# Performance work log

Measured on AMD Instinct MI355X. Metric: run time of the kernel, lower is better.

Reference implementation:

```python
"""Two-layer interleaved hybrid decoder trunk (causal).

Layer i uses token mixer (i mod 2):
  mixer A (even layers): sliding-window grouped-query attention, window 128, with
    learned per-head attention sinks, evaluated on banded 128-query blocks that
    read their own block plus the previous key block.
  mixer B (odd layers): differential attention; two causal softmax maps per head,
    A1 - lambda * A2 weights the values, per-head RMSNorm, scaled by (1 - lambda_init).
 Both mixers use ALiBi linear distance penalties -m_h * (t - s) with geometric slopes.
Every layer is followed by a gated MLP whose up-projection output passes through a
causal depthwise convolution (width 3) before the GELU gate. Sandwich RMSNorm wraps
every sub-layer; the post-norm output is added to the residual.

Input  x: (BATCH, SEQ, D_MODEL) float32.  Output: (BATCH, SEQ, D_MODEL).
"""
import math
import jax, jax.numpy as jnp
from jax import lax

D_MODEL = 1024
BATCH = 8
SEQ = 4096
DEPTH = 2

N_MIXERS = 2
EPS = 1e-6
BLOCK = 128
SWA_HEADS = 16
SWA_KV_HEADS = 2
SWA_HEAD_DIM = 64
WINDOW = 128
SWA_GROUP = SWA_HEADS // SWA_KV_HEADS
SWA_QKV_DIM = (SWA_HEADS + 2 * SWA_KV_HEADS) * SWA_HEAD_DIM
DIFF_HEADS = 8
DIFF_HEAD_DIM = 64
DIFF_QKV_DIM = 3 * DIFF_HEADS * 2 * DIFF_HEAD_DIM
D_FF = 2816
CONV_WIDTH = 3

N_A_LAYERS = (DEPTH + 1) // 2
N_B_LAYERS = DEPTH // 2


def rmsnorm(x, g):
    xf = x.astype(jnp.float32)
    y = xf * lax.rsqrt(jnp.mean(xf * xf, axis=-1, keepdims=True) + EPS)
    return (y * g.astype(jnp.float32)).astype(x.dtype)


def alibi_slopes(n_heads):
    return jnp.exp2(-8.0 * (jnp.arange(n_heads, dtype=jnp.float32) + 1.0) / n_heads)


def diff_lambda_init(layer_idx):
    return 0.8 - 0.6 * math.exp(-0.3 * layer_idx)


def sliding_window_attention(h, w_qkv, sinks, w_o):
    B, S, _ = h.shape
    nb = S // BLOCK
    qkv = h @ w_qkv
    q, k, v = jnp.split(qkv, [SWA_HEADS * SWA_HEAD_DIM,
                              (SWA_HEADS + SWA_KV_HEADS) * SWA_HEAD_DIM], axis=-1)
    q = q.reshape(B, nb, BLOCK, SWA_KV_HEADS, SWA_GROUP, SWA_HEAD_DIM)
    k = k.reshape(B, nb, BLOCK, SWA_KV_HEADS, SWA_HEAD_DIM)
    v = v.reshape(B, nb, BLOCK, SWA_KV_HEADS, SWA_HEAD_DIM)

    def with_prev(t):
        prev = jnp.pad(t[:, :-1], ((0, 0), (1, 0), (0, 0), (0, 0), (0, 0)))
        return jnp.concatenate([prev, t], axis=2)

    kb, vb = with_prev(k), with_prev(v)
    scale = SWA_HEAD_DIM ** -0.5
    scores = jnp.einsum('bnqkgd,bnskd->bnkgqs', q, kb).astype(jnp.float32) * scale
    qi = jnp.arange(BLOCK)[:, None]
    kj = jnp.arange(2 * BLOCK)[None, :]
    dist = qi + BLOCK - kj
    kpos = jnp.arange(nb)[:, None, None] * BLOCK - BLOCK + kj[None]
    valid = (dist >= 0)[None] & (dist < WINDOW)[None] & (kpos >= 0)
    slopes = alibi_slopes(SWA_HEADS).reshape(SWA_KV_HEADS, SWA_GROUP)
    bias = -slopes[:, :, None, None] * dist.astype(jnp.float32)
    scores = jnp.where(valid[None, :, None, None], scores + bias[None, None], -jnp.inf)
    sink = sinks.astype(jnp.float32).reshape(SWA_KV_HEADS, SWA_GROUP)[None, None, :, :, None, None]
    sink = jnp.broadcast_to(sink, scores.shape[:-1] + (1,))
    probs = jax.nn.softmax(jnp.concatenate([scores, sink], axis=-1), axis=-1)[..., :-1]
    out = jnp.einsum('bnkgqs,bnskd->bnqkgd', probs.astype(vb.dtype), vb)
    return out.reshape(B, S, SWA_HEADS * SWA_HEAD_DIM) @ w_o


def differential_attention(h, w_qkv, lam_q1, lam_k1, lam_q2, lam_k2, subln_g, w_o, lambda_init):
    B, S, _ = h.shape
    H, d = DIFF_HEADS, DIFF_HEAD_DIM
    nqb = S // BLOCK
    qkv = h @ w_qkv
    q, k, v = jnp.split(qkv, 3, axis=-1)
    q = q.reshape(B, S, H, 2, d)
    k = k.reshape(B, S, H, 2, d)
    v = v.reshape(B, S, H, 2 * d)
    lam = (jnp.exp(jnp.sum(lam_q1.astype(jnp.float32) * lam_k1.astype(jnp.float32)))
           - jnp.exp(jnp.sum(lam_q2.astype(jnp.float32) * lam_k2.astype(jnp.float32)))
           + lambda_init)
    slopes = alibi_slopes(H)[:, None, None, None]
    scale = d ** -0.5
    kpos = jnp.arange(S)
    qb = jnp.moveaxis(q.reshape(B, nqb, BLOCK, H, 2, d), 1, 0)

    def query_block(args):
        q_blk, n = args
        s = jnp.einsum('bqhcd,bshcd->bhcqs', q_blk, k).astype(jnp.float32) * scale
        qpos = n * BLOCK + jnp.arange(BLOCK)
        dist = (qpos[:, None] - kpos[None, :])
        s = jnp.where(dist >= 0, s - slopes * dist.astype(jnp.float32), -jnp.inf)
        p = jax.nn.softmax(s, axis=-1)
        a = p[:, :, 0] - lam * p[:, :, 1]
        return jnp.einsum('bhqs,bshe->bqhe', a.astype(v.dtype), v)

    o = lax.map(query_block, (qb, jnp.arange(nqb)))
    o = jnp.moveaxis(o, 0, 1).reshape(B, S, H, 2 * d)
    o = rmsnorm(o, subln_g) * (1.0 - lambda_init)
    return o.reshape(B, S, H * 2 * d) @ w_o


def conv_ffn(h, w_up, conv_w, conv_b, w_down):
    S = h.shape[1]
    u = h @ w_up
    up = jnp.pad(u, ((0, 0), (CONV_WIDTH - 1, 0), (0, 0)))
    c = conv_b
    for tap in range(CONV_WIDTH):
        c = c + conv_w[tap] * up[:, tap:tap + S]
    g, val = jnp.split(c, 2, axis=-1)
    return (jax.nn.gelu(g, approximate=True) * val) @ w_down


def setup_inputs(seed: int = 0) -> dict:
    key = jax.random.key(seed)
    ks = jax.random.split(key, 24)
    f32 = jnp.float32

    def nrm(k, shape, scale):
        return jax.random.normal(k, shape, f32) * scale

    def gain(k, shape):
        return 1.0 + 0.02 * jax.random.normal(k, shape, f32)

    return {
        "x": jax.random.normal(ks[0], (BATCH, SEQ, D_MODEL), f32),
        "mix_pre_g": gain(ks[1], (DEPTH, D_MODEL)),
        "mix_post_g": gain(ks[2], (DEPTH, D_MODEL)),
        "ffn_pre_g": gain(ks[3], (DEPTH, D_MODEL)),
        "ffn_post_g": gain(ks[4], (DEPTH, D_MODEL)),
        "swa_w_qkv": nrm(ks[5], (N_A_LAYERS, D_MODEL, SWA_QKV_DIM), D_MODEL ** -0.5),
        "swa_sinks": nrm(ks[6], (N_A_LAYERS, SWA_HEADS), 1.0),
        "swa_w_o": nrm(ks[7], (N_A_LAYERS, SWA_HEADS * SWA_HEAD_DIM, D_MODEL),
                        (SWA_HEADS * SWA_HEAD_DIM) ** -0.5),
        "diff_w_qkv": nrm(ks[8], (N_B_LAYERS, D_MODEL, DIFF_QKV_DIM), D_MODEL ** -0.5),
        "diff_lam_q1": nrm(ks[9], (N_B_LAYERS, DIFF_HEAD_DIM), 0.1),
        "diff_lam_k1": nrm(ks[10], (N_B_LAYERS, DIFF_HEAD_DIM), 0.1),
        "diff_lam_q2": nrm(ks[11], (N_B_LAYERS, DIFF_HEAD_DIM), 0.1),
        "diff_lam_k2": nrm(ks[12], (N_B_LAYERS, DIFF_HEAD_DIM), 0.1),
        "diff_subln_g": gain(ks[13], (N_B_LAYERS, 2 * DIFF_HEAD_DIM)),
        "diff_w_o": nrm(ks[14], (N_B_LAYERS, DIFF_HEADS * 2 * DIFF_HEAD_DIM, D_MODEL),
                         (DIFF_HEADS * 2 * DIFF_HEAD_DIM) ** -0.5),
        "ffn_w_up": nrm(ks[15], (DEPTH, D_MODEL, 2 * D_FF), D_MODEL ** -0.5),
        "ffn_conv_w": nrm(ks[16], (DEPTH, CONV_WIDTH, 2 * D_FF), CONV_WIDTH ** -0.5),
        "ffn_conv_b": nrm(ks[17], (DEPTH, 2 * D_FF), 0.01),
        "ffn_w_down": nrm(ks[18], (DEPTH, D_FF, D_MODEL), D_FF ** -0.5),
    }


def reference(x, mix_pre_g, mix_post_g, ffn_pre_g, ffn_post_g,
              swa_w_qkv, swa_sinks, swa_w_o,
              diff_w_qkv, diff_lam_q1, diff_lam_k1, diff_lam_q2, diff_lam_k2,
              diff_subln_g, diff_w_o,
              ffn_w_up, ffn_conv_w, ffn_conv_b, ffn_w_down):
    for i in range(DEPTH):
        h = rmsnorm(x, mix_pre_g[i])
        j = i // N_MIXERS
        if i % N_MIXERS == 0:
            m = sliding_window_attention(h, swa_w_qkv[j], swa_sinks[j], swa_w_o[j])
        else:
            m = differential_attention(h, diff_w_qkv[j], diff_lam_q1[j], diff_lam_k1[j],
                                       diff_lam_q2[j], diff_lam_k2[j], diff_subln_g[j],
                                       diff_w_o[j], diff_lambda_init(i))
        x = x + rmsnorm(m, mix_post_g[i])
        h = rmsnorm(x, ffn_pre_g[i])
        f = conv_ffn(h, ffn_w_up[i], ffn_conv_w[i], ffn_conv_b[i], ffn_w_down[i])
        x = x + rmsnorm(f, ffn_post_g[i])
    return x
```

## Files before the change

kernel.hip:

```cpp
#include <hip/hip_runtime.h>
#include <hip/hip_cooperative_groups.h>
#include <cstdio>
#include <cstdint>
namespace cg = cooperative_groups;
namespace pg8 {
#define PG8_LAS __attribute__((address_space(3)))
typedef unsigned short bf16_t;
typedef short bf16x8 __attribute__((ext_vector_type(8)));
typedef float f32x4 __attribute__((ext_vector_type(4)));
typedef unsigned u32x4 __attribute__((ext_vector_type(4)));
constexpr int BM = 256, BK = 64, HALF = 128, HTB = HALF * BK * 2  , STAGE_BYTES = 8 * HTB, NXCD = 8, WGM = 8;

__host__ __device__ __forceinline__ int lds_byte(int r, int c) { const int st = (r >> 4) * 2 + (c >> 5), rr = r & 15, cc = c & 31, ob = rr * 64 + cc * 2; return st * 1024 + (ob ^ (((ob >> 9) & 1) << 5)); }
__host__ __device__ __forceinline__ void stage_rc(int b, int& R, int& C) { const int st = b / 1024, sb = b % 1024, swz = sb ^ (((sb >> 9) & 1) << 5); R = (st >> 1) * 16 + swz / 64; C = (st & 1) * 32 + (swz % 64) / 2; }
__host__ __device__ __forceinline__ int perm32(int rho) { const int n = rho >> 4, i = rho & 15; return 8 * (i >> 2) + 4 * n + (i & 3); }

struct Unit { int pm, pn; };
struct Gemm { const bf16_t* A; const bf16_t* Bt; int M, N, K; };

struct StaticOrder {
    int nM, nN, nwg, G, c;
    __host__ __device__ void init(int M, int N, int G_, int c_) { nM = M / BM; nN = N / BM; nwg = nM * nN; G = G_; c = c_; }
    __host__ __device__ bool next(int i, Unit& u) const {
        const long L = (long)i * G + c; if (L >= nwg) return false;
        int wgid = (int)L; { const int q = nwg / NXCD, r = nwg % NXCD, xcd = wgid % NXCD, off = wgid / NXCD; wgid = (xcd < r ? xcd * (q + 1) : r * (q + 1) + (xcd - r) * q) + off; }
        const int nig = WGM * nN, gid = wgid / nig, fm = gid * WGM, gsz = (nM - fm) < WGM ? (nM - fm) : WGM;
        u.pm = fm + ((wgid % nig) % gsz); u.pn = (wgid % nig) / gsz; return true;
    }
    __device__ __forceinline__ void a_ready(const Unit&) const {}
    __device__ __forceinline__ void done(const Unit&) const {}
};

__device__ __forceinline__ unsigned cvt_pk_bf16(float lo, float hi) { unsigned r; asm volatile("v_cvt_pk_bf16_f32 %0, %1, %2" : "=v"(r) : "v"(lo), "v"(hi)); return r; }
typedef float f32x2 __attribute__((ext_vector_type(2)));
__device__ __forceinline__ f32x2 gelu_pk(f32x2 v) {
    const f32x2 av = __builtin_elementwise_abs(v), d = av * 0.2316418882f + 1.0f;
    f32x2 t; t.x = __builtin_amdgcn_rcpf(d.x); t.y = __builtin_amdgcn_rcpf(d.y);
    f32x2 q = t * 0.5307027145f + (-0.7265760135f); q = q * t + 0.7107068705f; q = q * t + (-0.142248368f); q = q * t + 0.127414796f; q = q * t;
    const f32x2 s = (v * v) * (-0.72134752044f);
    f32x2 e; e.x = __builtin_amdgcn_exp2f(s.x); e.y = __builtin_amdgcn_exp2f(s.y);
    const f32x2 m = v * (q * e), r = v - m;
    f32x2 o; o.x = v.x < 0.f ? m.x : r.x; o.y = v.y < 0.f ? m.y : r.y; return o;
}

template <int ACT  > struct EpiBf16 {
    static constexpr bool PERM = true, AFTER_DRAIN = false; static_assert(ACT == 0 || ACT == 1, "EpiBf16: ACT is 0 (none) or 1 (gelu_pk)");
    bf16_t* O; int ldc; const float* bias; int split_cols; size_t split_stride; float scale0;
    __device__ __forceinline__ void operator()(const f32x4 (&acc)[2][2][4][2], const Unit& u, int wr, int wc, int fr, int fq) const {
        const int row0 = u.pm * BM + wr * 64 + fr; int colt = u.pn * BM; bf16_t* base = O;
        float sc = 1.f; if (split_cols) { const int t = colt / split_cols; base += (size_t)t * split_stride; colt -= t * split_cols; if (t == 0) sc = scale0; }
        const int col0 = colt + wc * 32 + 8 * fq, bcol0 = u.pn * BM + wc * 32 + 8 * fq;
        f32x4 bv[2][2];
#pragma unroll
        for (int bj = 0; bj < 2; ++bj)
#pragma unroll
            for (int n = 0; n < 2; ++n) bv[bj][n] = bias ? *(const f32x4*)(bias + bcol0 + bj * HALF + 4 * n) : (f32x4){0.f, 0.f, 0.f, 0.f};
#pragma unroll
        for (int ai = 0; ai < 2; ++ai)
#pragma unroll
            for (int m = 0; m < 4; ++m) { bf16_t* rowp = base + (size_t)(row0 + ai * HALF + m * 16) * ldc + col0;
#pragma unroll
                for (int bj = 0; bj < 2; ++bj) { f32x4 v0 = acc[ai][bj][m][0] + bv[bj][0], v1 = acc[ai][bj][m][1] + bv[bj][1];
                    if (ACT == 1) { f32x2 a = gelu_pk((f32x2){v0[0], v0[1]}), b = gelu_pk((f32x2){v0[2], v0[3]}), c = gelu_pk((f32x2){v1[0], v1[1]}), d = gelu_pk((f32x2){v1[2], v1[3]});
                        v0 = (f32x4){a.x, a.y, b.x, b.y}; v1 = (f32x4){c.x, c.y, d.x, d.y}; }
                    v0 = v0 * sc; v1 = v1 * sc; u32x4 w; w.x = cvt_pk_bf16(v0[0], v0[1]); w.y = cvt_pk_bf16(v0[2], v0[3]); w.z = cvt_pk_bf16(v1[0], v1[1]); w.w = cvt_pk_bf16(v1[2], v1[3]);
                    *(u32x4*)(rowp + bj * HALF) = w; } }
    }
};
template <class Epi, class Sched, bool ALIGN_EPI = false, bool SP2 = false>
__device__ __forceinline__ void gemm_phase(PG8_LAS unsigned char* lds, const Gemm g, const Sched& S, const Epi& E) {
    const int tid = threadIdx.x, wid = __builtin_amdgcn_readfirstlane(tid >> 6), lane = tid & 63, wr = wid >> 2, wc = wid & 3, fr = lane & 15, fq = lane >> 4;
    const int K = g.K, nt = K / BK;
    unsigned voffA[2], voffB[2];
#pragma unroll
    for (int i = 0; i < 2; ++i) { int R, C; stage_rc(tid * 16 + i * 8192, R, C); const int Rb = Epi::PERM ? ((R & ~31) + perm32(R & 31)) : R;
        voffA[i] = (unsigned)(R * K + C) * 2u; voffB[i] = (unsigned)(Rb * K + C) * 2u; }
    const size_t kstep = (size_t)(BK * 2);
    const size_t hstep = (size_t)HALF * K * 2;
    const size_t tstep = 2 * hstep;
    const unsigned ldsw = (unsigned)wid * 1024u;
    const int aoff = lds_byte(wr * 64 + fr, fq * 8), boff = lds_byte(wc * 32 + fr, fq * 8);
#define PG8_SA(b, h) (((b) * 2 + (h)) * HTB)
#define PG8_SB(b, h) ((4 + (b) * 2 + (h)) * HTB)
#define PG8_STAGE(bufoff, gbase, voff) do { _Pragma("unroll") for (int _i = 0; _i < 2; ++_i) \
        __builtin_amdgcn_global_load_lds((const unsigned*)((const char*)(gbase) + (voff)[_i]), (PG8_LAS unsigned*)(lds + (bufoff) + ldsw + _i * 8192), 16, 0, 0); } while (0)
#define PG8_LDA(dst, b, h) do { _Pragma("unroll") for (int m = 0; m < 4; ++m) _Pragma("unroll") for (int k = 0; k < 2; ++k) dst[m][k] = *(const PG8_LAS bf16x8*)(lds + PG8_SA(b, h) + aoff + m * 2048 + k * 1024); } while (0)
#define PG8_LDB(dst, b, h) do { _Pragma("unroll") for (int n = 0; n < 2; ++n) _Pragma("unroll") for (int k = 0; k < 2; ++k) dst[n][k] = *(const PG8_LAS bf16x8*)(lds + PG8_SB(b, h) + boff + n * 2048 + k * 1024); } while (0)
#define PG8_MMA(ai, bj, At, Bt) do { __builtin_amdgcn_s_setprio(1); _Pragma("unroll") for (int m = 0; m < 4; ++m) _Pragma("unroll") for (int n = 0; n < 2; ++n) _Pragma("unroll") for (int k = 0; k < 2; ++k) \
        acc[ai][bj][m][n] = __builtin_amdgcn_mfma_f32_16x16x32_bf16(Bt[n][k], At[m][k], acc[ai][bj][m][n], 0, 0, 0); __builtin_amdgcn_s_setprio(0); } while (0)
#define PG8_WAIT_V(n) asm volatile("s_waitcnt vmcnt(" #n ")" ::: "memory")
#define PG8_WAIT_L(n) asm volatile("s_waitcnt lgkmcnt(" #n ")" ::: "memory")
#define PG8_BAR __builtin_amdgcn_s_barrier()
#define PG8_SCHED __builtin_amdgcn_sched_barrier(0)
    Unit cur, nxt; int ui = 0;
    if (!S.next(0, cur)) return;
    f32x4 acc[2][2][4][2];
#pragma unroll
    for (int a = 0; a < 2; ++a)
#pragma unroll
        for (int b = 0; b < 2; ++b)
#pragma unroll
            for (int m = 0; m < 4; ++m)
#pragma unroll
                for (int n = 0; n < 2; ++n) acc[a][b][m][n] = (f32x4){0.f, 0.f, 0.f, 0.f};
    bf16x8 At[4][2], B0[2][2], B1[2][2];
    const char* cA = (const char*)g.A + (size_t)cur.pm * tstep; const char* cB = (const char*)g.Bt + (size_t)cur.pn * tstep;
    S.a_ready(cur);
    if constexpr (SP2) {
        PG8_STAGE(PG8_SB(0, 0), cB, voffB); PG8_STAGE(PG8_SB(0, 1), cB + hstep, voffB); PG8_STAGE(PG8_SA(0, 0), cA, voffA); PG8_STAGE(PG8_SA(0, 1), cA + hstep, voffA);
        if (wr == 1) PG8_BAR;
        PG8_WAIT_V(2); PG8_BAR;
        PG8_STAGE(PG8_SB(1, 0), cB + kstep, voffB); PG8_STAGE(PG8_SA(1, 0), cA + kstep, voffA); PG8_STAGE(PG8_SB(1, 1), cB + hstep + kstep, voffB);
        PG8_WAIT_V(6); PG8_BAR;
    } else {
        PG8_STAGE(PG8_SB(0, 0), cB, voffB); PG8_STAGE(PG8_SA(0, 0), cA, voffA); PG8_STAGE(PG8_SB(0, 1), cB + hstep, voffB); PG8_STAGE(PG8_SA(0, 1), cA + hstep, voffA);
        if (wr == 1) PG8_BAR;
        PG8_WAIT_V(4); PG8_BAR;
        PG8_STAGE(PG8_SB(1, 0), cB + kstep, voffB); PG8_STAGE(PG8_SA(1, 0), cA + kstep, voffA); PG8_STAGE(PG8_SB(1, 1), cB + hstep + kstep, voffB);
        PG8_WAIT_V(6); PG8_BAR;
    }
    for (;;) {
        const bool has_next = S.next(ui + 1, nxt);
        const char* nA = has_next ? (const char*)g.A + (size_t)nxt.pm * tstep : cA; const char* nB = has_next ? (const char*)g.Bt + (size_t)nxt.pn * tstep : cB;
        for (int t = 0; t < nt; t += 2) {
            const bool last = (t == nt - 2);
            const char* a1 = cA + (size_t)(t + 1) * kstep;
            const char* a2 = last ? nA : cA + (size_t)(t + 2) * kstep; const char* b2 = last ? nB : cB + (size_t)(t + 2) * kstep;
            const char* a3 = a2 + kstep; const char* b3 = b2 + kstep;
            if (last && has_next) S.a_ready(nxt);
            if constexpr (SP2) {
            PG8_LDB(B0, 0, 0); PG8_LDB(B1, 0, 1); PG8_SCHED; PG8_LDA(At, 0, 0); PG8_STAGE(PG8_SA(1, 1), a1 + hstep, voffA);
            PG8_WAIT_V(8); PG8_WAIT_L(0); PG8_BAR; PG8_MMA(0, 0, At, B0); PG8_MMA(0, 1, At, B1); PG8_BAR; PG8_SCHED;
            PG8_LDA(At, 0, 1); PG8_STAGE(PG8_SB(0, 0), b2, voffB); PG8_STAGE(PG8_SB(0, 1), b2 + hstep, voffB); PG8_STAGE(PG8_SA(0, 0), a2, voffA);
            PG8_WAIT_V(8); PG8_WAIT_L(0); PG8_BAR; PG8_MMA(1, 0, At, B0); PG8_MMA(1, 1, At, B1); PG8_BAR; PG8_SCHED;
            PG8_LDB(B0, 1, 0); PG8_LDB(B1, 1, 1); PG8_SCHED; PG8_LDA(At, 1, 0); PG8_STAGE(PG8_SA(0, 1), a2 + hstep, voffA);
            PG8_WAIT_V(8); PG8_WAIT_L(0); PG8_BAR; PG8_MMA(0, 0, At, B0); PG8_MMA(0, 1, At, B1); PG8_BAR; PG8_SCHED;
            PG8_LDA(At, 1, 1); PG8_STAGE(PG8_SB(1, 0), b3, voffB); PG8_STAGE(PG8_SB(1, 1), b3 + hstep, voffB); PG8_STAGE(PG8_SA(1, 0), a3, voffA);
            PG8_WAIT_V(8); PG8_WAIT_L(0); PG8_BAR; PG8_MMA(1, 0, At, B0); PG8_MMA(1, 1, At, B1); PG8_BAR; PG8_SCHED;
            } else {
            PG8_LDB(B0, 0, 0); PG8_SCHED; PG8_LDA(At, 0, 0); PG8_STAGE(PG8_SA(1, 1), a1 + hstep, voffA);
            PG8_WAIT_L(8); PG8_BAR; PG8_WAIT_L(0); PG8_MMA(0, 0, At, B0); PG8_BAR; PG8_SCHED;
            PG8_LDB(B1, 0, 1); PG8_STAGE(PG8_SB(0, 0), b2, voffB);
            PG8_BAR; PG8_WAIT_L(0); PG8_MMA(0, 1, At, B1); PG8_BAR;
            PG8_LDA(At, 0, 1); PG8_STAGE(PG8_SA(0, 0), a2, voffA);
            PG8_BAR; PG8_WAIT_L(0); PG8_MMA(1, 0, At, B0); PG8_BAR; PG8_SCHED;
            PG8_STAGE(PG8_SB(0, 1), b2 + hstep, voffB);
            PG8_WAIT_V(6); PG8_BAR; PG8_MMA(1, 1, At, B1); PG8_BAR;
            PG8_LDB(B0, 1, 0); PG8_SCHED; PG8_LDA(At, 1, 0); PG8_STAGE(PG8_SA(0, 1), a2 + hstep, voffA);
            PG8_WAIT_L(8); PG8_BAR; PG8_WAIT_L(0); PG8_MMA(0, 0, At, B0); PG8_BAR; PG8_SCHED;
            PG8_LDB(B1, 1, 1); PG8_STAGE(PG8_SB(1, 0), b3, voffB);
            PG8_BAR; PG8_WAIT_L(0); PG8_MMA(0, 1, At, B1); PG8_BAR;
            PG8_LDA(At, 1, 1); PG8_STAGE(PG8_SA(1, 0), a3, voffA);
            PG8_BAR; PG8_WAIT_L(0); PG8_MMA(1, 0, At, B0); PG8_BAR; PG8_SCHED;
            PG8_STAGE(PG8_SB(1, 1), b3 + hstep, voffB);
            PG8_WAIT_V(6); PG8_BAR; PG8_MMA(1, 1, At, B1); PG8_BAR;
            }
        }
        if constexpr (ALIGN_EPI) { if (wr == 0) PG8_BAR; }
        if constexpr (!Epi::AFTER_DRAIN) { E(acc, cur, wr, wc, fr, fq); S.done(cur); }
        if (!has_next) break;
#pragma unroll
        for (int a = 0; a < 2; ++a)
#pragma unroll
            for (int b = 0; b < 2; ++b)
#pragma unroll
                for (int m = 0; m < 4; ++m)
#pragma unroll
                    for (int n = 0; n < 2; ++n) acc[a][b][m][n] = (f32x4){0.f, 0.f, 0.f, 0.f};
        cur = nxt; cA = nA; cB = nB; ++ui;
        if constexpr (ALIGN_EPI) { if (wr == 1) PG8_BAR; }
    }
    PG8_WAIT_V(0);
    if constexpr (!ALIGN_EPI) { if (wr == 0) PG8_BAR; }
    PG8_BAR;
    if constexpr (Epi::AFTER_DRAIN) { E.fused(acc, cur, wr, wc, fr, fq, lds, wid, lane); S.done(cur); }
#undef PG8_SA
#undef PG8_SB
#undef PG8_STAGE
#undef PG8_LDA
#undef PG8_LDB
#undef PG8_MMA
#undef PG8_WAIT_V
#undef PG8_WAIT_L
#undef PG8_BAR
#undef PG8_SCHED
}
}
#ifndef PG8_SP2
#define PG8_SP2 true
#endif
#ifndef PG8_ALIGN
#define PG8_ALIGN true
#endif

constexpr int NB = 8, SEQ = 4096, DM = 1024, MTOK = NB * SEQ;
constexpr int SWA_QKV = 1280, DIFF_QKV = 3072, DFF = 2816, DUP = 2 * DFF;
constexpr float EPS = 1e-6f;
constexpr float LOG2E = 1.4426950408889634f;
constexpr float C2 = 0.125f * LOG2E;
constexpr float LAMBDA_INIT1 = 0.35550906759096926f;

#define LAS __attribute__((address_space(3)))
typedef unsigned short bf16;
typedef float f32x4 __attribute__((ext_vector_type(4)));
typedef float f32x16 __attribute__((ext_vector_type(16)));
typedef short bf16x8 __attribute__((ext_vector_type(8)));
typedef short s16x4 __attribute__((ext_vector_type(4)));
typedef unsigned u32x4 __attribute__((ext_vector_type(4)));
typedef unsigned u32x2 __attribute__((ext_vector_type(2)));

constexpr int NWAVES = 8, NTHREADS = 512;
constexpr int LDS_BYTES = 135168;

constexpr size_t MiB = 1u << 20;
constexpr size_t WS_WQKV0 = 0;
constexpr size_t WS_WO0   = 3 * MiB;
constexpr size_t WS_WQKV1 = 5 * MiB;
constexpr size_t WS_WO1   = 11 * MiB;
constexpr size_t WS_WUP0  = 13 * MiB;
constexpr size_t WS_WUP1  = 24 * MiB;
constexpr size_t WS_WDN0  = 35 * MiB;
constexpr size_t WS_WDN1  = 41 * MiB;
constexpr size_t WS_H     = 48 * MiB;
constexpr size_t WS_QKV   = 112 * MiB;
constexpr size_t WS_AO    = 304 * MiB;
constexpr size_t WS_MO    = 368 * MiB;
constexpr size_t WS_UG    = 112 * MiB;
constexpr size_t WS_UV    = 288 * MiB;
constexpr size_t WS_HALO  = 464 * MiB;
constexpr size_t WS_END   = 488 * MiB;

__device__ __forceinline__ unsigned f2bf(float f) { unsigned u = __builtin_bit_cast(unsigned, f); return (u + 0x7fffu + ((u >> 16) & 1u)) >> 16; }
__device__ __forceinline__ unsigned pk2(float lo, float hi) { return f2bf(lo) | (f2bf(hi) << 16); }
__device__ __forceinline__ float bf2f(unsigned short b) { return __builtin_bit_cast(float, (unsigned)b << 16); }
__device__ __forceinline__ float bflo(unsigned w) { return __builtin_bit_cast(float, w << 16); }
__device__ __forceinline__ float bfhi(unsigned w) { return __builtin_bit_cast(float, w & 0xffff0000u); }
__device__ __forceinline__ float wave_sum(float v) {
#pragma unroll
    for (int o = 1; o < 64; o <<= 1) v += __shfl_xor(v, o);
    return v;
}

struct Args {
    const float* x; const float* mix_pre_g; const float* mix_post_g; const float* ffn_pre_g; const float* ffn_post_g;
    const float* swa_w_qkv; const float* swa_sinks; const float* swa_w_o;
    const float* diff_w_qkv; const float* lq1; const float* lk1; const float* lq2; const float* lk2; const float* subln_g; const float* diff_w_o;
    const float* w_up; const float* conv_w; const float* conv_b; const float* w_down;
    float* out; unsigned char* ws; int ph_lo, ph_hi;
};

__device__ __forceinline__ void transpose_item(const float* W, int K, int N, bf16* WT, LAS float* scr, int item, int lane) {
    const int nblk = N / 32, kb = item / nblk, nb = item % nblk, k0 = 64 * kb, n0 = 32 * nb;
#pragma unroll 8
    for (int i = 0; i < 32; ++i) { const int kk = 2 * i + (lane >> 5); scr[kk * 33 + (lane & 31)] = W[(size_t)(k0 + kk) * N + n0 + (lane & 31)]; }
    asm volatile("s_waitcnt lgkmcnt(0)" ::: "memory");
    const int c = lane & 7;
#pragma unroll
    for (int j = 0; j < 4; ++j) { const int n = (lane >> 3) + 8 * j; const LAS float* s = scr + (8 * c) * 33 + n;
        u32x4 o; o.x = pk2(s[0 * 33], s[1 * 33]); o.y = pk2(s[2 * 33], s[3 * 33]); o.z = pk2(s[4 * 33], s[5 * 33]); o.w = pk2(s[6 * 33], s[7 * 33]);
        *(u32x4*)(WT + (size_t)(n0 + n) * K + k0 + 8 * c) = o; }
    asm volatile("s_waitcnt lgkmcnt(0)" ::: "memory");
}

template <int MODE>
__device__ __forceinline__ void norm_rows(const float* xin, const bf16* mrow, const float* gpost, const float* gnext, float* xout, bf16* hout, int gw, int ngw, int lane) {
    for (int row = gw; row < MTOK; row += ngw) {
        const f32x4* xr = (const f32x4*)(xin + (size_t)row * DM) + lane;
        f32x4 v[4];
#pragma unroll
        for (int j = 0; j < 4; ++j) v[j] = xr[64 * j];
        if (MODE == 1) {
            const u32x2* mr = (const u32x2*)(mrow + (size_t)row * DM) + lane;
            f32x4 mv[4]; float s = 0.f;
#pragma unroll
            for (int j = 0; j < 4; ++j) { const u32x2 w = mr[64 * j]; mv[j] = (f32x4){bflo(w.x), bfhi(w.x), bflo(w.y), bfhi(w.y)};
                s += (mv[j].x * mv[j].x + mv[j].y * mv[j].y) + (mv[j].z * mv[j].z + mv[j].w * mv[j].w); }
            const float rs = 1.0f / sqrtf(wave_sum(s) * (1.f / DM) + EPS);
            f32x4* xo = (f32x4*)(xout + (size_t)row * DM) + lane;
#pragma unroll
            for (int j = 0; j < 4; ++j) { const f32x4 g = ((const f32x4*)gpost)[lane + 64 * j]; v[j] = v[j] + mv[j] * rs * g; xo[64 * j] = v[j]; }
        }
        if (MODE == 0 || gnext != nullptr) {
            const float* gg = (MODE == 0) ? gpost : gnext;
            float s = 0.f;
#pragma unroll
            for (int j = 0; j < 4; ++j) s += (v[j].x * v[j].x + v[j].y * v[j].y) + (v[j].z * v[j].z + v[j].w * v[j].w);
            const float rs = 1.0f / sqrtf(wave_sum(s) * (1.f / DM) + EPS);
            u32x2* ho = (u32x2*)(hout + (size_t)row * DM) + lane;
#pragma unroll
            for (int j = 0; j < 4; ++j) { const f32x4 g = ((const f32x4*)gg)[lane + 64 * j]; const f32x4 y = v[j] * rs * g; u32x2 w; w.x = pk2(y.x, y.y); w.y = pk2(y.z, y.w); ho[64 * j] = w; }
        }
    }
}

__device__ __forceinline__ float gelu_tanh(float g) {
    const float z = 0.7978845608028654f * (g + 0.044715f * g * g * g);
    const float e = __builtin_amdgcn_exp2f(-2.0f * LOG2E * z);
    return g * __builtin_amdgcn_rcpf(1.0f + e);
}
__device__ __forceinline__ void unpack8(const u32x4 w, float* f) { f[0] = bflo(w.x); f[1] = bfhi(w.x); f[2] = bflo(w.y); f[3] = bfhi(w.y); f[4] = bflo(w.z); f[5] = bfhi(w.z); f[6] = bflo(w.w); f[7] = bfhi(w.w); }
constexpr int CONV_RUN = 16;
__device__ __forceinline__ void conv_gelu_phase(bf16* UG, const bf16* UV, const bf16* HALO, const float* cw, const float* cb, int gtid, int ngt) {
    constexpr int NCH = DFF / 8;
    constexpr int NTASK = NCH * (MTOK / CONV_RUN);
    for (int task = gtid; task < NTASK; task += ngt) {
        const int ch = task % NCH, run = task / NCH, t0 = run * CONV_RUN, c0 = ch * 8;
        float wg[3][8], wv[3][8], bg[8], bv[8];
#pragma unroll
        for (int tap = 0; tap < 3; ++tap) {
            const f32x4 a = *(const f32x4*)(cw + tap * DUP + c0), b = *(const f32x4*)(cw + tap * DUP + c0 + 4);
            const f32x4 c = *(const f32x4*)(cw + tap * DUP + DFF + c0), d = *(const f32x4*)(cw + tap * DUP + DFF + c0 + 4);
#pragma unroll
            for (int k = 0; k < 4; ++k) { wg[tap][k] = a[k]; wg[tap][4 + k] = b[k]; wv[tap][k] = c[k]; wv[tap][4 + k] = d[k]; }
        }
        { const f32x4 a = *(const f32x4*)(cb + c0), b = *(const f32x4*)(cb + c0 + 4), c = *(const f32x4*)(cb + DFF + c0), d = *(const f32x4*)(cb + DFF + c0 + 4);
#pragma unroll
          for (int k = 0; k < 4; ++k) { bg[k] = a[k]; bg[4 + k] = b[k]; bv[k] = c[k]; bv[4 + k] = d[k]; } }
        float g2[8], g1[8], v2[8], v1[8];
        const bool seq_start = (t0 % SEQ) == 0;
        if (seq_start) {
#pragma unroll
            for (int k = 0; k < 8; ++k) { g2[k] = 0.f; g1[k] = 0.f; v2[k] = 0.f; v1[k] = 0.f; }
        } else {
            unpack8(*(const u32x4*)(HALO + (size_t)((run - 1) * 2 + 0) * DFF + c0), g2); unpack8(*(const u32x4*)(HALO + (size_t)((run - 1) * 2 + 1) * DFF + c0), g1);
            unpack8(*(const u32x4*)(UV + (size_t)(t0 - 2) * DFF + c0), v2); unpack8(*(const u32x4*)(UV + (size_t)(t0 - 1) * DFF + c0), v1);
        }
#pragma unroll 4
        for (int t = 0; t < CONV_RUN; ++t) {
            float g0[8], v0[8];
            unpack8(*(const u32x4*)(UG + (size_t)(t0 + t) * DFF + c0), g0); unpack8(*(const u32x4*)(UV + (size_t)(t0 + t) * DFF + c0), v0);
            float r[8];
#pragma unroll
            for (int k = 0; k < 8; ++k) {
                const float cgv = bg[k] + wg[0][k] * g2[k] + wg[1][k] * g1[k] + wg[2][k] * g0[k];
                const float cvv = bv[k] + wv[0][k] * v2[k] + wv[1][k] * v1[k] + wv[2][k] * v0[k];
                r[k] = gelu_tanh(cgv) * cvv;
                g2[k] = g1[k]; g1[k] = g0[k]; v2[k] = v1[k]; v1[k] = v0[k];
            }
            u32x4 o; o.x = pk2(r[0], r[1]); o.y = pk2(r[2], r[3]); o.z = pk2(r[4], r[5]); o.w = pk2(r[6], r[7]);
            *(u32x4*)(UG + (size_t)(t0 + t) * DFF + c0) = o;
        }
    }
}

struct EpiUp {
    static constexpr bool PERM = true, AFTER_DRAIN = false;
    bf16* UG; bf16* UV; bf16* HALO;
    __device__ __forceinline__ void operator()(const pg8::f32x4 (&acc)[2][2][4][2], const pg8::Unit& u, int wr, int wc, int fr, int fq) const {
        const int row0 = u.pm * 256 + wr * 64 + fr; int colt = u.pn * 256; bf16* base = UG; bool gate = true;
        if (colt >= DFF) { colt -= DFF; base = UV; gate = false; }
        const int col0 = colt + wc * 32 + 8 * fq;
#pragma unroll
        for (int ai = 0; ai < 2; ++ai)
#pragma unroll
            for (int m = 0; m < 4; ++m) { const int row = row0 + ai * 128 + m * 16; bf16* rowp = base + (size_t)row * DFF + col0;
#pragma unroll
                for (int bj = 0; bj < 2; ++bj) { const pg8::f32x4 v0 = acc[ai][bj][m][0], v1 = acc[ai][bj][m][1];
                    u32x4 w; w.x = pg8::cvt_pk_bf16(v0[0], v0[1]); w.y = pg8::cvt_pk_bf16(v0[2], v0[3]); w.z = pg8::cvt_pk_bf16(v1[0], v1[1]); w.w = pg8::cvt_pk_bf16(v1[2], v1[3]);
                    *(u32x4*)(rowp + bj * 128) = w;
                    if (gate && fr >= 14) *(u32x4*)(HALO + (size_t)((row >> 4) * 2 + (fr - 14)) * DFF + col0 + bj * 128) = w; } }
    }
};

typedef short v4i16_t __attribute__((ext_vector_type(4)));
__device__ __forceinline__ int pi32(int r) { return (r & ~12) | ((r & 4) << 1) | ((r & 8) >> 1); }
__device__ __forceinline__ s16x4 tr_read(LAS const unsigned char* p) { return __builtin_bit_cast(s16x4, __builtin_amdgcn_ds_read_tr16_b64_v4i16((LAS v4i16_t*)p)); }

template <int NDB, int VP>
__device__ __forceinline__ void attn_block(f32x16 (&o)[NDB], float& m, float& l, const bf16x8 (&qf)[4], LAS const unsigned char* kp, LAS const unsigned char* vp,
                                           int rel0, float slope2, bool mask, int window) {
    f32x16 s = {};
#pragma unroll
    for (int ks = 0; ks < 4; ++ks) { const bf16x8 kf = *(LAS const bf16x8*)(kp + ks * 32); s = __builtin_amdgcn_mfma_f32_32x32x16_bf16(kf, qf[ks], s, 0, 0, 0); }
    const float base = slope2 * (float)rel0;
#pragma unroll
    for (int i = 0; i < 16; ++i) { const int off = (i & 7) + 16 * (i >> 3); s[i] = fmaf(s[i], C2, fmaf(slope2, (float)off, base)); }
    if (mask) {
#pragma unroll
        for (int i = 0; i < 16; ++i) { const int rel = rel0 + (i & 7) + 16 * (i >> 3); if (rel > 0 || rel <= -window) s[i] = -INFINITY; }
    }
    float mx = fmaxf(fmaxf(s[0], s[1]), fmaxf(s[2], s[3]));
#pragma unroll
    for (int i = 4; i < 16; i += 4) mx = fmaxf(mx, fmaxf(fmaxf(s[i], s[i + 1]), fmaxf(s[i + 2], s[i + 3])));
    mx = fmaxf(mx, __shfl_xor(mx, 32));
    const float mn = fmaxf(m, mx);
    const float alpha = __builtin_amdgcn_exp2f(m - mn);
    m = mn;
    float ls = 0.f;
#pragma unroll
    for (int i = 0; i < 16; ++i) { s[i] = __builtin_amdgcn_exp2f(s[i] - mn); ls += s[i]; }
    l = l * alpha + ls;
    if (!__all(alpha == 1.0f)) {
#pragma unroll
        for (int db = 0; db < NDB; ++db)
#pragma unroll
            for (int i = 0; i < 16; ++i) o[db][i] *= alpha;
    }
    bf16x8 pf[2];
#pragma unroll
    for (int ss = 0; ss < 2; ++ss) { u32x4 w; w.x = pg8::cvt_pk_bf16(s[8 * ss + 0], s[8 * ss + 1]); w.y = pg8::cvt_pk_bf16(s[8 * ss + 2], s[8 * ss + 3]);
        w.z = pg8::cvt_pk_bf16(s[8 * ss + 4], s[8 * ss + 5]); w.w = pg8::cvt_pk_bf16(s[8 * ss + 6], s[8 * ss + 7]); pf[ss] = __builtin_bit_cast(bf16x8, w); }
#pragma unroll
    for (int ss = 0; ss < 2; ++ss)
#pragma unroll
        for (int db = 0; db < NDB; ++db) {
            LAS const unsigned char* a = vp + (16 * ss) * VP + db * 64;
            const s16x4 lo = tr_read(a), hi4 = tr_read(a + 4 * VP);
            const bf16x8 vf = (bf16x8){lo[0], lo[1], lo[2], lo[3], hi4[0], hi4[1], hi4[2], hi4[3]};
            o[db] = __builtin_amdgcn_mfma_f32_32x32x16_bf16(vf, pf[ss], o[db], 0, 0, 0);
        }
}

__device__ __forceinline__ void swa_attn_phase(LAS unsigned char* lds, const bf16* QKV, bf16* AO, const float* sinks, int tid, int lane, int wave) {
    constexpr int KP = 144, VP = 192, KBYTES = 256 * KP;
    const int r32 = lane & 31, hi = lane >> 5;
    LAS const unsigned char* kbase = lds + pi32(r32) * KP + hi * 16;
    LAS const unsigned char* vbase = lds + KBYTES + (8 * hi + ((lane & 15) >> 2)) * VP + (16 * ((lane >> 4) & 1) + 4 * (lane & 3)) * 2;
    for (int u = blockIdx.x; u < NB * 2 * 32; u += gridDim.x) {
        const int b = u >> 6, kvh = (u >> 5) & 1, n = u & 31, hq = kvh * 8 + wave;
        const int j0 = (n == 0) ? 128 : 0;
        const size_t rowbase = (size_t)b * SEQ;
#pragma unroll
        for (int i = 0; i < 4; ++i) {
            const int cidx = tid + 512 * i, row = cidx >> 3, ch = cidx & 7;
            if (row >= j0) {
                const bf16* g = QKV + (rowbase + (size_t)(n * 128 - 128 + row)) * SWA_QKV + 1024 + kvh * 64 + ch * 8;
                const u32x4 kv = *(const u32x4*)g, vv = *(const u32x4*)(g + 128);
                *(LAS u32x4*)(lds + row * KP + ch * 16) = kv; *(LAS u32x4*)(lds + KBYTES + row * VP + ch * 16) = vv;
            }
        }
        __syncthreads();
        const float slope2 = exp2f(-0.5f * (float)(hq + 1)) * LOG2E;
        const float sink2 = sinks[hq] * LOG2E;
        for (int qb = 0; qb < 4; ++qb) {
            const int Q0 = n * 128 + 32 * qb;
            const bf16* qptr = QKV + (rowbase + (size_t)(Q0 + r32)) * SWA_QKV + hq * 64 + hi * 8;
            bf16x8 qf[4];
#pragma unroll
            for (int ks = 0; ks < 4; ++ks) qf[ks] = *(const bf16x8*)(qptr + ks * 16);
            f32x16 o[2]; o[0] = f32x16{}; o[1] = f32x16{};
            float m = -1e30f, l = 0.f;
            for (int k = 0; k < 5; ++k) {
                const int kb_abs = Q0 - 32 * k; if (kb_abs < 0) break;
                const int trow = 128 + 32 * qb - 32 * k;
                attn_block<2, VP>(o, m, l, qf, kbase + trow * KP, vbase + trow * VP, kb_abs + 8 * hi - (Q0 + r32), slope2, (k == 0 || k == 4), 128);
            }
            const float lt = l + __shfl_xor(l, 32) + __builtin_amdgcn_exp2f(sink2 - m);
            const float inv = 1.0f / lt;
            bf16* op = AO + (rowbase + (size_t)(Q0 + r32)) * DM + hq * 64 + 4 * hi;
#pragma unroll
            for (int db = 0; db < 2; ++db)
#pragma unroll
                for (int a = 0; a < 4; ++a) { u32x2 w; w.x = pk2(o[db][4 * a] * inv, o[db][4 * a + 1] * inv); w.y = pk2(o[db][4 * a + 2] * inv, o[db][4 * a + 3] * inv);
                    *(u32x2*)(op + 32 * db + 8 * a) = w; }
        }
        __syncthreads();
    }
}

__device__ __forceinline__ void diff_attn_phase(LAS unsigned char* lds, const bf16* QKV, bf16* AO, const float* lq1, const float* lk1, const float* lq2, const float* lk2, const float* subg,
                                                int tid, int lane, int wave) {
    constexpr int KP = 272, VP = 320, KBYTES = 64 * KP, STAGE = KBYTES + 64 * VP;
    const int r32 = lane & 31, hi = lane >> 5, rg = wave & 3, c = wave >> 2;
    const float lam = expf(wave_sum(lq1[lane] * lk1[lane])) - expf(wave_sum(lq2[lane] * lk2[lane])) + LAMBDA_INIT1;
    const int koff = pi32(r32) * KP + c * 128 + hi * 16;
    const int voff = KBYTES + (8 * hi + ((lane & 15) >> 2)) * VP + (16 * ((lane >> 4) & 1) + 4 * (lane & 3)) * 2;
    const int srow0 = tid >> 4, sch = tid & 15;
    for (int p = blockIdx.x; p < 1024; p += gridDim.x) {
        const int bh = p >> 4, sidx = p & 15, b = bh >> 3, h = bh & 7;
        const size_t rowbase = (size_t)b * SEQ;
        const float slope2 = exp2f(-(float)(h + 1)) * LOG2E;
        for (int which = 0; which < 2; ++which) {
            const int qblk = which ? 31 - sidx : sidx;
            const int qrow0 = qblk * 128 + rg * 32;
            const bf16* qptr = QKV + (rowbase + (size_t)(qrow0 + r32)) * DIFF_QKV + (h * 2 + c) * 64 + hi * 8;
            bf16x8 qf[4];
#pragma unroll
            for (int ks = 0; ks < 4; ++ks) qf[ks] = *(const bf16x8*)(qptr + ks * 16);
            f32x16 o[4];
#pragma unroll
            for (int db = 0; db < 4; ++db) o[db] = f32x16{};
            float m = -1e30f, l = 0.f;
            const int ntiles = 2 * qblk + 2;
            const bf16* gk = QKV + (rowbase + (size_t)srow0) * DIFF_QKV + 1024 + h * 128 + sch * 8;
            u32x4 kr[2], vr[2];
            {   const bf16* g = gk + (size_t)((ntiles - 1) * 64) * DIFF_QKV;
#pragma unroll
                for (int i = 0; i < 2; ++i) { kr[i] = *(const u32x4*)(g + (size_t)(32 * i) * DIFF_QKV); vr[i] = *(const u32x4*)(g + (size_t)(32 * i) * DIFF_QKV + 1024); } }
            for (int t = ntiles - 1; t >= 0; --t) {
                LAS unsigned char* st = lds + (t & 1) * STAGE;
#pragma unroll
                for (int i = 0; i < 2; ++i) { *(LAS u32x4*)(st + (srow0 + 32 * i) * KP + sch * 16) = kr[i]; *(LAS u32x4*)(st + KBYTES + (srow0 + 32 * i) * VP + sch * 16) = vr[i]; }
                __syncthreads();
                if (t > 0) { const bf16* g = gk + (size_t)((t - 1) * 64) * DIFF_QKV;
#pragma unroll
                    for (int i = 0; i < 2; ++i) { kr[i] = *(const u32x4*)(g + (size_t)(32 * i) * DIFF_QKV); vr[i] = *(const u32x4*)(g + (size_t)(32 * i) * DIFF_QKV + 1024); } }
#pragma unroll
                for (int blk = 1; blk >= 0; --blk) {
                    const int kb_abs = t * 64 + blk * 32;
                    if (kb_abs > qrow0 + 31) continue;
                    attn_block<4, VP>(o, m, l, qf, st + koff + blk * 32 * KP, st + voff + blk * 32 * VP, kb_abs + 8 * hi - (qrow0 + r32), slope2, kb_abs + 31 > qrow0, 1 << 30);
                }
            }
            const float inv = 1.0f / (l + __shfl_xor(l, 32));
            __syncthreads();
            LAS float* xch = (LAS float*)lds;
            if (c == 1) {
#pragma unroll
                for (int db = 0; db < 4; ++db)
#pragma unroll
                    for (int i = 0; i < 16; ++i) { const int d = 32 * db + (i & 3) + 8 * (i >> 2) + 4 * hi; xch[(rg * 128 + d) * 32 + r32] = o[db][i] * inv; }
            }
            __syncthreads();
            if (c == 0) {
                float ssq = 0.f;
#pragma unroll
                for (int db = 0; db < 4; ++db)
#pragma unroll
                    for (int i = 0; i < 16; ++i) { const int d = 32 * db + (i & 3) + 8 * (i >> 2) + 4 * hi; const float v = o[db][i] * inv - lam * xch[(rg * 128 + d) * 32 + r32]; o[db][i] = v; ssq += v * v; }
                ssq += __shfl_xor(ssq, 32);
                const float rs = (1.0f - LAMBDA_INIT1) / sqrtf(ssq * (1.0f / 128.0f) + EPS);
                bf16* op = AO + (rowbase + (size_t)(qrow0 + r32)) * DM + h * 128 + 4 * hi;
#pragma unroll
                for (int db = 0; db < 4; ++db)
#pragma unroll
                    for (int a = 0; a < 4; ++a) { const f32x4 g = *(const f32x4*)(subg + 32 * db + 8 * a + 4 * hi);
                        u32x2 w; w.x = pk2(o[db][4 * a] * rs * g.x, o[db][4 * a + 1] * rs * g.y); w.y = pk2(o[db][4 * a + 2] * rs * g.z, o[db][4 * a + 3] * rs * g.w);
                        *(u32x2*)(op + 32 * db + 8 * a) = w; }
            }
            __syncthreads();
        }
    }
}

__global__ void __launch_bounds__(NTHREADS, 2) hybrid_fwd(Args a) {
    extern __shared__ __attribute__((aligned(16))) unsigned char lds_raw[];
    LAS unsigned char* lds = (LAS unsigned char*)lds_raw;
    const int tid = threadIdx.x, lane = tid & 63, wave = __builtin_amdgcn_readfirstlane(tid >> 6);
    const int G = gridDim.x, gw = blockIdx.x * NWAVES + wave, ngw = G * NWAVES;
    unsigned char* ws = a.ws;
    bf16* Wqkv0 = (bf16*)(ws + WS_WQKV0); bf16* Wo0 = (bf16*)(ws + WS_WO0); bf16* Wqkv1 = (bf16*)(ws + WS_WQKV1); bf16* Wo1 = (bf16*)(ws + WS_WO1);
    bf16* Wup[2] = {(bf16*)(ws + WS_WUP0), (bf16*)(ws + WS_WUP1)}; bf16* Wdn[2] = {(bf16*)(ws + WS_WDN0), (bf16*)(ws + WS_WDN1)};
    bf16* H = (bf16*)(ws + WS_H); bf16* QKV = (bf16*)(ws + WS_QKV); bf16* AO = (bf16*)(ws + WS_AO); bf16* MO = (bf16*)(ws + WS_MO);
    bf16* UG = (bf16*)(ws + WS_UG); bf16* UV = (bf16*)(ws + WS_UV); bf16* HALO = (bf16*)(ws + WS_HALO);
    const int lo = a.ph_lo, hi = a.ph_hi;
#define IN(k) (lo <= (k) && (k) < hi)
#define SEAM(k) do { if (IN(k) && IN((k) + 1)) cg::this_grid().sync(); } while (0)
#define GEMM_BF16(Aptr, Btptr, Nn, Kk, Optr) do { pg8::Gemm g{(const pg8::bf16_t*)(Aptr), (const pg8::bf16_t*)(Btptr), MTOK, (Nn), (Kk)}; pg8::StaticOrder S; S.init(MTOK, (Nn), G, (int)blockIdx.x); \
        pg8::EpiBf16<0> E{(pg8::bf16_t*)(Optr), (Nn), nullptr, 0, 0, 1.f}; pg8::gemm_phase<pg8::EpiBf16<0>, pg8::StaticOrder, PG8_ALIGN, PG8_SP2>(lds, g, S, E); } while (0)

    if (IN(0)) {
        LAS float* scr = (LAS float*)(lds + wave * 16384);
        constexpr int I0 = (DM / 64) * (SWA_QKV / 32), I1 = (DM / 64) * (DM / 32), I2 = (DM / 64) * (DIFF_QKV / 32), I3 = I1, I4 = (DM / 64) * (DUP / 32), I5 = I4, I6 = (DFF / 64) * (DM / 32), I7 = I6;
        constexpr int NIT = I0 + I1 + I2 + I3 + I4 + I5 + I6 + I7;
        for (int it = gw; it < NIT; it += ngw) {
            int r = it;
            if (r < I0) { transpose_item(a.swa_w_qkv, DM, SWA_QKV, Wqkv0, scr, r, lane); continue; } r -= I0;
            if (r < I1) { transpose_item(a.swa_w_o, DM, DM, Wo0, scr, r, lane); continue; } r -= I1;
            if (r < I2) { transpose_item(a.diff_w_qkv, DM, DIFF_QKV, Wqkv1, scr, r, lane); continue; } r -= I2;
            if (r < I3) { transpose_item(a.diff_w_o, DM, DM, Wo1, scr, r, lane); continue; } r -= I3;
            if (r < I4) { transpose_item(a.w_up, DM, DUP, Wup[0], scr, r, lane); continue; } r -= I4;
            if (r < I5) { transpose_item(a.w_up + (size_t)DM * DUP, DM, DUP, Wup[1], scr, r, lane); continue; } r -= I5;
            if (r < I6) { transpose_item(a.w_down, DFF, DM, Wdn[0], scr, r, lane); continue; } r -= I6;
            transpose_item(a.w_down + (size_t)DFF * DM, DFF, DM, Wdn[1], scr, r, lane);
        }
        norm_rows<0>(a.x, nullptr, a.mix_pre_g, nullptr, nullptr, H, gw, ngw, lane);
    }
    SEAM(0);
    if (IN(1)) GEMM_BF16(H, Wqkv0, SWA_QKV, DM, QKV);
    SEAM(1);
    if (IN(2)) swa_attn_phase(lds, QKV, AO, a.swa_sinks, tid, lane, wave);
    SEAM(2);
    if (IN(3)) GEMM_BF16(AO, Wo0, DM, DM, MO);
    SEAM(3);
    if (IN(4)) norm_rows<1>(a.x, MO, a.mix_post_g, a.ffn_pre_g, a.out, H, gw, ngw, lane);
    SEAM(4);
#define FFN_PHASES(P, L) \
    if (IN(P)) { pg8::Gemm g{(const pg8::bf16_t*)H, (const pg8::bf16_t*)Wup[L], MTOK, DUP, DM}; pg8::StaticOrder S; S.init(MTOK, DUP, G, (int)blockIdx.x); EpiUp E{UG, UV, HALO}; \
        pg8::gemm_phase<EpiUp, pg8::StaticOrder, PG8_ALIGN, PG8_SP2>(lds, g, S, E); } \
    SEAM(P); \
    if (IN((P) + 1)) conv_gelu_phase(UG, UV, HALO, a.conv_w + (size_t)(L) * 3 * DUP, a.conv_b + (size_t)(L) * DUP, blockIdx.x * NTHREADS + tid, G * NTHREADS); \
    SEAM((P) + 1); \
    if (IN((P) + 2)) GEMM_BF16(UG, Wdn[L], DM, DFF, MO); \
    SEAM((P) + 2);
    FFN_PHASES(5, 0)
    if (IN(8)) norm_rows<1>(a.out, MO, a.ffn_post_g, a.mix_pre_g + DM, a.out, H, gw, ngw, lane);
    SEAM(8);
    if (IN(9)) GEMM_BF16(H, Wqkv1, DIFF_QKV, DM, QKV);
    SEAM(9);
    if (IN(10)) diff_attn_phase(lds, QKV, AO, a.lq1, a.lk1, a.lq2, a.lk2, a.subln_g, tid, lane, wave);
    SEAM(10);
    if (IN(11)) GEMM_BF16(AO, Wo1, DM, DM, MO);
    SEAM(11);
    if (IN(12)) norm_rows<1>(a.out, MO, a.mix_post_g + DM, a.ffn_pre_g + DM, a.out, H, gw, ngw, lane);
    SEAM(12);
    FFN_PHASES(13, 1)
    if (IN(16)) norm_rows<1>(a.out, MO, a.ffn_post_g + DM, nullptr, a.out, H, gw, ngw, lane);
#undef IN
#undef SEAM
}

#ifndef MK_PER_PHASE
#define MK_PER_PHASE 0
#endif
constexpr int NPHASES = 17;

extern "C" void kernel_launch(void* const* d_in, const int* in_sizes, int n_in, void* d_out, int out_size, void* d_ws, size_t ws_size, hipStream_t stream) {
    static int grid = 0;
    if (grid == 0) {
        if (n_in != 19 || in_sizes[0] != MTOK * DM || out_size != MTOK * DM || ws_size < WS_END) {
            fprintf(stderr, "kernel_launch: unexpected sizes n_in %d in0 %d out %d ws %zu (need %zu)\n", n_in, n_in > 0 ? in_sizes[0] : -1, out_size, ws_size, (size_t)WS_END); grid = -1; return; }
        int dev = 0, cus = 0, per_cu = 0;
        (void)hipGetDevice(&dev); (void)hipDeviceGetAttribute(&cus, hipDeviceAttributeMultiprocessorCount, dev);
        if (hipFuncSetAttribute((const void*)hybrid_fwd, hipFuncAttributeMaxDynamicSharedMemorySize, LDS_BYTES) != hipSuccess) { fprintf(stderr, "kernel_launch: hipFuncSetAttribute failed\n"); grid = -1; return; }
        if (hipOccupancyMaxActiveBlocksPerMultiprocessor(&per_cu, (const void*)hybrid_fwd, NTHREADS, LDS_BYTES) != hipSuccess || per_cu < 1) { fprintf(stderr, "kernel_launch: occupancy query says %d\n", per_cu); per_cu = 1; }
        (void)hipGetLastError();
        grid = cus * 1;
        if (grid <= 0) grid = 256;
    }
    if (grid < 0) return;
    Args a{};
    a.x = (const float*)d_in[0]; a.mix_pre_g = (const float*)d_in[1]; a.mix_post_g = (const float*)d_in[2]; a.ffn_pre_g = (const float*)d_in[3]; a.ffn_post_g = (const float*)d_in[4];
    a.swa_w_qkv = (const float*)d_in[5]; a.swa_sinks = (const float*)d_in[6]; a.swa_w_o = (const float*)d_in[7];
    a.diff_w_qkv = (const float*)d_in[8]; a.lq1 = (const float*)d_in[9]; a.lk1 = (const float*)d_in[10]; a.lq2 = (const float*)d_in[11]; a.lk2 = (const float*)d_in[12];
    a.subln_g = (const float*)d_in[13]; a.diff_w_o = (const float*)d_in[14];
    a.w_up = (const float*)d_in[15]; a.conv_w = (const float*)d_in[16]; a.conv_b = (const float*)d_in[17]; a.w_down = (const float*)d_in[18];
    a.out = (float*)d_out; a.ws = (unsigned char*)d_ws;
#if MK_PER_PHASE
    for (int p = 0; p < NPHASES; ++p) { a.ph_lo = p; a.ph_hi = p + 1; hipLaunchKernelGGL(hybrid_fwd, dim3(grid), dim3(NTHREADS), LDS_BYTES, stream, a); }
#else
    a.ph_lo = 0; a.ph_hi = NPHASES;
    void* args[] = {&a};
    hipError_t e = hipLaunchCooperativeKernel((const void*)hybrid_fwd, dim3(grid), dim3(NTHREADS), args, LDS_BYTES, stream);
    if (e != hipSuccess) fprintf(stderr, "kernel_launch: cooperative launch failed: %s (grid %d)\n", hipGetErrorString(e), grid);
#endif
}
```

Baseline: 3.111 ms.

## Replace cooperative grid syncs with hierarchical per-XCD atomic barrier

Result: faster. 2.824 ms (-9.2%).

```diff
diff --git a/kernel.hip b/kernel.hip
--- a/kernel.hip
+++ b/kernel.hip
@@ -228,7 +228,9 @@
 constexpr size_t WS_UG    = 112 * MiB;
 constexpr size_t WS_UV    = 288 * MiB;
 constexpr size_t WS_HALO  = 464 * MiB;
-constexpr size_t WS_END   = 488 * MiB;
+constexpr size_t WS_CTL   = 488 * MiB;
+constexpr size_t CTL_BYTES = 16384;
+constexpr size_t WS_END   = 489 * MiB;
 
 __device__ __forceinline__ unsigned f2bf(float f) { unsigned u = __builtin_bit_cast(unsigned, f); return (u + 0x7fffu + ((u >> 16) & 1u)) >> 16; }
 __device__ __forceinline__ unsigned pk2(float lo, float hi) { return f2bf(lo) | (f2bf(hi) << 16); }
@@ -533,6 +535,74 @@
     }
 }
 
+#define XB_TMO      128
+#define XB_XCNT(j)  (256  + 64 * (j))
+#define XB_XSUB(j)  (1280 + 64 * (j))
+#define XB_XGEN(j)  (2304 + 64 * (j))
+#define XB_TOP      3328
+#define XB_TOPGEN   3392
+#define XCD_BAR_WORDS 3456
+#define XB_SPIN_CAP (1u << 18)
+
+__device__ __forceinline__ unsigned xb_ld(unsigned* p)              { return __hip_atomic_load(p, __ATOMIC_RELAXED, __HIP_MEMORY_SCOPE_AGENT); }
+__device__ __forceinline__ unsigned xb_add(unsigned* p, unsigned v) { return __hip_atomic_fetch_add(p, v, __ATOMIC_RELAXED, __HIP_MEMORY_SCOPE_AGENT); }
+__device__ __forceinline__ unsigned xb_xcc_id() { return (unsigned)__builtin_amdgcn_s_getreg((3 << 11) | 20) & 0xFu; }
+#define XB_SPIN(cond, bar) do { unsigned _sp = 0; while (cond) { __builtin_amdgcn_s_sleep(1); \
+    if ((++_sp & 255u) == 0u) { if (xb_ld(&(bar)[XB_TMO])) break; if (_sp > XB_SPIN_CAP) { atomicAdd(&(bar)[XB_TMO], 1u); break; } } } } while (0)
+
+struct XcdBarrier {
+    unsigned* bar; unsigned x;
+    volatile LAS unsigned* st;
+};
+
+__device__ __forceinline__ XcdBarrier xcd_barrier_post(unsigned* bar, volatile LAS unsigned* st) {
+    XcdBarrier b; b.bar = bar; b.x = xb_xcc_id(); b.st = st;
+    if (threadIdx.x == 0) (void)xb_add(&bar[XB_XCNT(b.x)], 1u);
+    return b;
+}
+__device__ __forceinline__ void xcd_barrier_complete(unsigned* bar, unsigned x, unsigned& nloc, unsigned& nx) {
+    const unsigned G = gridDim.x * gridDim.y * gridDim.z;
+    unsigned sum, cnt, mine, sp = 0u;
+    for (;;) {
+        sum = 0u; cnt = 0u; mine = 0u;
+#pragma unroll
+        for (unsigned j = 0; j < 16; ++j) { const unsigned c = xb_ld(&bar[XB_XCNT(j)]); sum += c; cnt += (c > 0u) ? 1u : 0u; mine = (j == x) ? c : mine; }
+        if (sum == G) break;
+        __builtin_amdgcn_s_sleep(1);
+        if ((++sp & 255u) == 0u) { if (xb_ld(&bar[XB_TMO])) break; if (sp > XB_SPIN_CAP) { atomicAdd(&bar[XB_TMO], 1u); break; } }
+    }
+    nloc = mine > 0u ? mine : 1u; nx = cnt > 0u ? cnt : 1u;
+}
+
+__device__ __forceinline__ void xcd_barrier(const XcdBarrier& b) {
+    asm volatile("s_waitcnt vmcnt(0)" ::: "memory");
+    __syncthreads();
+    if (threadIdx.x == 0) {
+        unsigned* bar = b.bar;
+        __builtin_amdgcn_s_waitcnt(0);
+        unsigned nloc = b.st[0], nx = b.st[1];
+        if (nloc == 0u) { xcd_barrier_complete(bar, b.x, nloc, nx); b.st[0] = nloc; b.st[1] = nx; }
+        const unsigned old = xb_add(&bar[XB_XSUB(b.x)], 1u);
+        const unsigned gen = old / nloc;
+        if (old + 1u == (gen + 1u) * nloc) {
+            __builtin_amdgcn_fence(__ATOMIC_RELEASE, "agent");
+            asm volatile("s_waitcnt vmcnt(0)" ::: "memory");
+            const unsigned og = xb_add(&bar[XB_TOP], 1u);
+            const unsigned tg = og / nx;
+            if (og + 1u == (tg + 1u) * nx) xb_add(&bar[XB_TOPGEN], 1u);
+            else XB_SPIN(xb_ld(&bar[XB_TOPGEN]) == tg, bar);
+            __builtin_amdgcn_fence(__ATOMIC_ACQUIRE, "agent");
+            xb_add(&bar[XB_XGEN(b.x)], 1u);
+            asm volatile("s_waitcnt vmcnt(0)" ::: "memory");
+        } else {
+            XB_SPIN(xb_ld(&bar[XB_XGEN(b.x)]) == gen, bar);
+            __builtin_amdgcn_fence(__ATOMIC_ACQUIRE, "agent");
+            asm volatile("s_waitcnt vmcnt(0)" ::: "memory");
+        }
+    }
+    __syncthreads();
+}
+
 __global__ void __launch_bounds__(NTHREADS, 2) hybrid_fwd(Args a) {
     extern __shared__ __attribute__((aligned(16))) unsigned char lds_raw[];
     LAS unsigned char* lds = (LAS unsigned char*)lds_raw;
@@ -544,8 +614,11 @@
     bf16* H = (bf16*)(ws + WS_H); bf16* QKV = (bf16*)(ws + WS_QKV); bf16* AO = (bf16*)(ws + WS_AO); bf16* MO = (bf16*)(ws + WS_MO);
     bf16* UG = (bf16*)(ws + WS_UG); bf16* UV = (bf16*)(ws + WS_UV); bf16* HALO = (bf16*)(ws + WS_HALO);
     const int lo = a.ph_lo, hi = a.ph_hi;
+    { LAS unsigned* misc = (LAS unsigned*)(lds + 131072); if (tid < 4) misc[tid] = 0u; }
+    __syncthreads();
+    const XcdBarrier xbar = xcd_barrier_post((unsigned*)(ws + WS_CTL), (volatile LAS unsigned*)(lds + 131072));
 #define IN(k) (lo <= (k) && (k) < hi)
-#define SEAM(k) do { if (IN(k) && IN((k) + 1)) cg::this_grid().sync(); } while (0)
+#define SEAM(k) do { if (IN(k) && IN((k) + 1)) { if ((k) == 0) cg::this_grid().sync(); else xcd_barrier(xbar); } } while (0)
 #define GEMM_BF16(Aptr, Btptr, Nn, Kk, Optr) do { pg8::Gemm g{(const pg8::bf16_t*)(Aptr), (const pg8::bf16_t*)(Btptr), MTOK, (Nn), (Kk)}; pg8::StaticOrder S; S.init(MTOK, (Nn), G, (int)blockIdx.x); \
         pg8::EpiBf16<0> E{(pg8::bf16_t*)(Optr), (Nn), nullptr, 0, 0, 1.f}; pg8::gemm_phase<pg8::EpiBf16<0>, pg8::StaticOrder, PG8_ALIGN, PG8_SP2>(lds, g, S, E); } while (0)
 
@@ -619,6 +692,7 @@
         if (grid <= 0) grid = 256;
     }
     if (grid < 0) return;
+    if (hipMemsetAsync((char*)d_ws + WS_CTL, 0, CTL_BYTES, stream) != hipSuccess) { fprintf(stderr, "kernel_launch: memset failed\n"); return; }
     Args a{};
     a.x = (const float*)d_in[0]; a.mix_pre_g = (const float*)d_in[1]; a.mix_post_g = (const float*)d_in[2]; a.ffn_pre_g = (const float*)d_in[3]; a.ffn_post_g = (const float*)d_in[4];
     a.swa_w_qkv = (const float*)d_in[5]; a.swa_sinks = (const float*)d_in[6]; a.swa_w_o = (const float*)d_in[7];
```
